# Performance work log

Hardware: AMD Instinct MI355X
Metric: run time of the kernel (lower is better)

The kernel has to match this reference:

```python
import jax
import jax.numpy as jnp
from jax import lax
import numpy as np

D_MODEL = 1024
BATCH = 32
SEQ = 2048
DEPTH = 4

GRID_W = 64
CTX_LEN = 256
EPS = 1e-6
NEG = -1e30
ROPE_THETA = 10000.0
Q_BLOCK = 128
CHUNK = 64

A_HEADS = 4
A_DK = 128
A_DV = 128
B_HEADS = 4
B_DQK = 64
B_DV = 128
B_CONV = 3
C_HEADS = 8
C_KV_HEADS = 2
C_DH = 64
D_HEADS = 4
D_Q_LORA = 256
D_KV_LORA = 128
D_NOPE = 128
D_ROPE = 64
D_DV = 128
N_BRANCH = 4
BRANCH_W = 512
D_FF = 4 * D_MODEL

KEY_COLS = (
    ('a_i', A_HEADS * A_DV),
    ('a_f_fwd', A_HEADS * A_DK),
    ('a_f_bwd', A_HEADS * A_DK),
    ('b_k', B_HEADS * B_DQK),
    ('b_v', B_HEADS * B_DV),
    ('b_gates', 4 * B_HEADS),
    ('c_k', C_KV_HEADS * C_DH),
    ('c_v', C_KV_HEADS * C_DH),
    ('d_ckv', D_KV_LORA),
    ('d_krope', D_ROPE),
)
QUERY_COLS = (
    ('a_q', A_HEADS * A_DK),
    ('a_g', A_HEADS * A_DV),
    ('b_q', B_HEADS * B_DQK),
    ('b_o', B_HEADS * B_DV),
    ('c_q', C_HEADS * C_DH),
    ('d_cq', D_Q_LORA),
    ('gates', N_BRANCH * D_MODEL),
)
KEY_WIDTH = sum(w for _, w in KEY_COLS)
IN_WIDTH = KEY_WIDTH + sum(w for _, w in QUERY_COLS)


def rms_norm(x, g):
    xf = x.astype(jnp.float32)
    y = xf * lax.rsqrt(jnp.mean(xf * xf, axis=-1, keepdims=True) + EPS)
    return (y * g.astype(jnp.float32)).astype(x.dtype)


def modulate(h, shift, scale):
    return h * (1.0 + scale) + shift


def split_cols(p, layout):
    sizes = [w for _, w in layout]
    parts = jnp.split(p, np.cumsum(sizes)[:-1].tolist(), axis=-1)
    return {name: part for (name, _), part in zip(layout, parts)}


def split_heads(x, h):
    return x.reshape(x.shape[0], x.shape[1], h, -1)


def to_heads(x, h):
    return split_heads(x, h).transpose(0, 2, 1, 3)


def from_heads(x):
    b, h, n, d = x.shape
    return x.transpose(0, 2, 1, 3).reshape(b, n, h * d)


def flip_time(t, rev):
    return jnp.flip(t, axis=2) if rev else t


def to_chunks(x):
    b, h, n = x.shape[:3]
    x = x.reshape(b, h, n // CHUNK, CHUNK, *x.shape[3:])
    return jnp.moveaxis(x, 2, 0)


def from_chunks(x):
    x = jnp.moveaxis(x, 0, 2)
    b, h, nc, l = x.shape[:4]
    return x.reshape(b, h, nc * l, *x.shape[4:])


def axial_rope_tables(row, col, rot_dim):
    quarter = rot_dim // 4
    inv_freq = ROPE_THETA ** (-jnp.arange(quarter, dtype=jnp.float32) / quarter)
    ang_r = row.astype(jnp.float32)[:, None] * inv_freq
    ang_c = col.astype(jnp.float32)[:, None] * inv_freq
    return (jnp.cos(ang_r)[:, None], jnp.sin(ang_r)[:, None], jnp.cos(ang_c)[:, None], jnp.sin(ang_c)[:, None])


def rope_rotate(x, cos, sin):
    x1, x2 = jnp.split(x, 2, axis=-1)
    return jnp.concatenate([x1 * cos - x2 * sin, x2 * cos + x1 * sin], axis=-1)


def rope_2d(x, tabs):
    cr, sr, cc, sc = tabs
    xr, xc = jnp.split(x, 2, axis=-1)
    return jnp.concatenate([rope_rotate(xr, cr, sr), rope_rotate(xc, cc, sc)], axis=-1).astype(x.dtype)


def block_attention(q, k, v, scale):
    b, nq, hk, g, dk = q.shape
    nb = nq // Q_BLOCK
    qb = q.reshape(b, nb, Q_BLOCK, hk, g, dk).transpose(1, 0, 2, 3, 4, 5)

    def one_block(qi):
        s = jnp.einsum('bqhgd,bmhd->bhgqm', qi, k, preferred_element_type=jnp.float32) * scale
        p = jax.nn.softmax(s, axis=-1)
        return jnp.einsum('bhgqm,bmhd->bqhgd', p.astype(v.dtype), v)

    out = lax.map(one_block, qb)
    return out.transpose(1, 0, 2, 3, 4, 5).reshape(b, nq, hk, g, v.shape[-1])


def short_conv(x, w):
    return lax.conv_general_dilated(x, w[:, None, :].astype(x.dtype), window_strides=(1,), padding='SAME',
                                    dimension_numbers=('NWC', 'WIO', 'NWC'), feature_group_count=x.shape[-1])


def hgrn2_gates(f_pre, lb):
    log_f = jnp.logaddexp(jnp.log(lb), jnp.log1p(-lb) + jax.nn.log_sigmoid(f_pre.astype(jnp.float32)))
    return to_heads(-jnp.expm1(log_f), A_HEADS), to_heads(log_f, A_HEADS)


def hgrn2_scan(q, k, v, log_f, s0):
    causal = jnp.tril(jnp.ones((CHUNK, CHUNK), dtype=bool))

    def step(s, inp):
        qc, kc, vc, lfc = inp
        bcum = jnp.cumsum(lfc, axis=2)
        rel = bcum[:, :, :, None, :] - bcum[:, :, None, :, :]
        decay = jnp.exp(jnp.where(causal[:, :, None], rel, NEG))
        a = jnp.einsum('bhtk,bhsk,bhtsk->bhts', qc, kc, decay)
        o = jnp.einsum('bhtk,bhkv->bhtv', qc * jnp.exp(bcum), s) + jnp.einsum('bhts,bhsv->bhtv', a, vc)
        blast = bcum[:, :, -1:, :]
        s_new = jnp.exp(blast[:, :, 0, :])[..., None] * s + jnp.einsum('bhsk,bhsv->bhkv', kc * jnp.exp(blast - bcum), vc)
        return s_new, o

    s_fin, o = lax.scan(step, s0, (to_chunks(q), to_chunks(k), to_chunks(v), to_chunks(log_f)))
    return from_chunks(o), s_fin


def hgrn2_final_state(k, v, log_f):
    bcum = jnp.cumsum(log_f, axis=2)
    return jnp.einsum('bhnk,bhnv->bhkv', k * jnp.exp(bcum[:, :, -1:, :] - bcum), v)


def hgrn2_mixer(lat, ctx, lb, norm_g, need_ctx_out):
    f32 = jnp.float32
    q_l = to_heads(jax.nn.silu(lat['a_q'].astype(f32)), A_HEADS)
    v_l = to_heads(lat['a_i'].astype(f32), A_HEADS)
    v_c = to_heads(ctx['a_i'].astype(f32), A_HEADS)
    q_c = to_heads(jax.nn.silu(ctx['a_q'].astype(f32)), A_HEADS) if need_ctx_out else None
    o_l, o_c = 0.0, 0.0
    for d, name in enumerate(('a_f_fwd', 'a_f_bwd')):
        rev = d == 1
        k_l, lf_l = hgrn2_gates(lat[name], lb[d])
        k_c, lf_c = hgrn2_gates(ctx[name], lb[d])
        if need_ctx_out:
            zero = jnp.zeros((v_c.shape[0], A_HEADS, A_DK, A_DV), f32)
            oc, s_ctx = hgrn2_scan(flip_time(q_c, rev), flip_time(k_c, rev), flip_time(v_c, rev),
                                   flip_time(lf_c, rev), zero)
            o_c = o_c + flip_time(oc, rev)
        else:
            s_ctx = hgrn2_final_state(flip_time(k_c, rev), flip_time(v_c, rev), flip_time(lf_c, rev))
        ol, _ = hgrn2_scan(flip_time(q_l, rev), flip_time(k_l, rev), flip_time(v_l, rev),
                           flip_time(lf_l, rev), s_ctx)
        o_l = o_l + flip_time(ol, rev)

    def readout(o, g):
        return (from_heads(rms_norm(o, norm_g)) * jax.nn.silu(g.astype(f32))).astype(g.dtype)

    return readout(o_l, lat['a_g']), (readout(o_c, ctx['a_g']) if need_ctx_out else None)


def mlstm_scan(q, k, v, ig, lf, state):
    causal = jnp.tril(jnp.ones((CHUNK, CHUNK), dtype=bool))

    def step(carry, inp):
        cmat, nvec, m = carry
        qc, kc, vc, igc, lfc = inp
        b = jnp.cumsum(lfc, axis=-1)
        dmat = jnp.where(causal, b[..., :, None] - b[..., None, :] + igc[..., None, :], NEG)
        inter = b + m[..., None]
        m_t = jnp.maximum(inter, jnp.max(dmat, axis=-1))
        w_inter = jnp.exp(inter - m_t)
        s = jnp.einsum('bhtk,bhsk->bhts', qc, kc) * jnp.exp(dmat - m_t[..., None])
        num = w_inter[..., None] * jnp.einsum('bhtk,bhkv->bhtv', qc, cmat) + jnp.einsum('bhts,bhsv->bhtv', s, vc)
        den = w_inter * jnp.einsum('bhtk,bhk->bht', qc, nvec) + jnp.sum(s, axis=-1)
        h = num / jnp.maximum(jnp.abs(den), jnp.exp(-m_t))[..., None]
        m_new = m_t[..., -1]
        dec = jnp.exp(b[..., -1] + m - m_new)
        wk = jnp.exp(b[..., -1:] - b + igc - m_new[..., None])
        c_new = dec[..., None, None] * cmat + jnp.einsum('bhs,bhsk,bhsv->bhkv', wk, kc, vc)
        n_new = dec[..., None] * nvec + jnp.einsum('bhs,bhsk->bhk', wk, kc)
        return (c_new, n_new, m_new), h

    fin, h = lax.scan(step, state, (to_chunks(q), to_chunks(k), to_chunks(v), to_chunks(ig), to_chunks(lf)))
    return from_chunks(h), fin


def mlstm_final_state(k, v, ig, lf):
    b = jnp.cumsum(lf, axis=-1)
    logw = b[..., -1:] - b + ig
    m = jnp.max(logw, axis=-1)
    w = jnp.exp(logw - m[..., None])
    return (jnp.einsum('bhn,bhnk,bhnv->bhkv', w, k, v), jnp.einsum('bhn,bhnk->bhk', w, k), m)


def mlstm_mixer(lat, ctx, gate_bias, conv_w, norm_g, need_ctx_out):
    f32 = jnp.float32

    def prep(side, with_q):
        b, n = side['b_v'].shape[:2]
        k = to_heads((jax.nn.silu(short_conv(side['b_k'], conv_w[1])) * B_DQK ** -0.5).astype(f32), B_HEADS)
        v = to_heads(side['b_v'].astype(f32), B_HEADS)
        q = to_heads(jax.nn.silu(short_conv(side['b_q'], conv_w[0])).astype(f32), B_HEADS) if with_q else None
        g = (side['b_gates'] + gate_bias).astype(f32).reshape(b, n, 4, B_HEADS).transpose(2, 0, 3, 1)
        return q, k, v, g

    q_l, k_l, v_l, g_l = prep(lat, True)
    q_c, k_c, v_c, g_c = prep(ctx, need_ctx_out)
    h_l, h_c = 0.0, 0.0
    for d in range(2):
        rev = d == 1
        ig_c, lf_c = g_c[2 * d], jax.nn.log_sigmoid(g_c[2 * d + 1])
        ig_l, lf_l = g_l[2 * d], jax.nn.log_sigmoid(g_l[2 * d + 1])
        if need_ctx_out:
            bsz = v_c.shape[0]
            zero = (jnp.zeros((bsz, B_HEADS, B_DQK, B_DV), f32), jnp.zeros((bsz, B_HEADS, B_DQK), f32),
                    jnp.full((bsz, B_HEADS), NEG, f32))
            hc, st = mlstm_scan(flip_time(q_c, rev), flip_time(k_c, rev), flip_time(v_c, rev),
                                flip_time(ig_c, rev), flip_time(lf_c, rev), zero)
            h_c = h_c + flip_time(hc, rev)
        else:
            st = mlstm_final_state(flip_time(k_c, rev), flip_time(v_c, rev), flip_time(ig_c, rev), flip_time(lf_c, rev))
        hl, _ = mlstm_scan(flip_time(q_l, rev), flip_time(k_l, rev), flip_time(v_l, rev),
                           flip_time(ig_l, rev), flip_time(lf_l, rev), st)
        h_l = h_l + flip_time(hl, rev)

    def readout(h, o):
        return (from_heads(rms_norm(h, norm_g)) * jax.nn.sigmoid(o.astype(f32))).astype(o.dtype)

    return readout(h_l, lat['b_o']), (readout(h_c, ctx['b_o']) if need_ctx_out else None)


def gqa_mixer(lat, ctx, q_g, k_g, tabs, need_ctx_out):
    grp = C_HEADS // C_KV_HEADS
    scale = C_DH ** -0.5

# ... rest of the reference not shown
```

## Files before the change

### kernel.hip

```cpp
#include <hip/hip_runtime.h>
#include <hip/hip_cooperative_groups.h>
#include <cstdio>
#include <cstdint>
namespace cg = cooperative_groups;

#ifndef PROBE
#define PROBE 0
#endif
#ifndef ONE_LAUNCH
#define ONE_LAUNCH 1
#endif

typedef unsigned short u16;
typedef short bf16x8 __attribute__((ext_vector_type(8)));
typedef short s16x4 __attribute__((ext_vector_type(4)));
typedef float f32x16 __attribute__((ext_vector_type(16)));
typedef float f32x2v __attribute__((ext_vector_type(2)));
typedef __bf16 bf16x2v __attribute__((ext_vector_type(2)));
#define DI __device__ __forceinline__
#define MFMA(a, b, c) __builtin_amdgcn_mfma_f32_32x32x16_bf16((a), (b), (c), 0, 0, 0)

constexpr int DM = 1024, NBATCH = 32, SEQ = 2048, CTXL = 256, DEPTH = 4, DFF = 4096;
constexpr int NG = 2, NB = 16, TPB = 2304, NTOK = NB * TPB;
constexpr int PS = 5376, NPC = 5328, INW = 9424;
constexpr int A_I = 0, A_FF = 512, A_FB = 1024, B_K = 1536, B_V = 1792, B_G = 2304, C_K = 2320, C_V = 2448,
              D_CKV = 2576, D_KR = 2704, A_Q = 2768, A_G = 3280, B_Q = 3792, B_O = 4048, C_Q = 4560, D_CQ = 5072;
constexpr float EPS = 1e-6f;
constexpr float LOG2E = 1.4426950408889634f;

constexpr size_t al256(size_t x) { return (x + 255) & ~(size_t)255; }
constexpr size_t OFF_WINT = 0;
constexpr size_t OFF_WGT = OFF_WINT + al256((size_t)PS * 1024 * 2);
constexpr size_t OFF_WBT = OFF_WGT + al256((size_t)4096 * 1024 * 2);
constexpr size_t OFF_WOT = OFF_WBT + al256((size_t)4 * 1024 * 512 * 2);
constexpr size_t OFF_W1T = OFF_WOT + al256((size_t)1024 * 1024 * 2);
constexpr size_t OFF_W2T = OFF_W1T + al256((size_t)4096 * 1024 * 2);
constexpr size_t OFF_WUQ = OFF_W2T + al256((size_t)1024 * 4096 * 2);
constexpr size_t OFF_WUK = OFF_WUQ + al256((size_t)768 * 256 * 2);
constexpr size_t OFF_WUV = OFF_WUK + al256((size_t)512 * 128 * 2);
constexpr size_t OFF_MOD = OFF_WUV + al256((size_t)512 * 128 * 2);
constexpr size_t OFF_LB = OFF_MOD + al256((size_t)4 * 33 * 6144 * 4);
constexpr size_t OFF_ROPE = OFF_LB + al256((size_t)4 * 2 * 512 * 4);
constexpr size_t OFF_CNT = OFF_ROPE + al256((size_t)2 * 64 * 16 * 4);
constexpr size_t OFF_BAR = OFF_CNT + 256;
constexpr size_t OFF_XC = OFF_BAR + al256(3456 * 4);
constexpr size_t OFF_XL = OFF_XC + al256((size_t)NBATCH * CTXL * DM * 2);
constexpr size_t OFF_P = OFF_XL + al256((size_t)NBATCH * SEQ * DM * 2);
constexpr size_t OFF_GB = OFF_P + al256((size_t)NTOK * PS * 2);
constexpr size_t OFF_KQ = OFF_GB + al256((size_t)NTOK * 16 * 4);
constexpr size_t OFF_H = OFF_KQ + al256((size_t)NTOK * 512 * 2);
constexpr size_t OFF_QD = OFF_H + al256((size_t)NTOK * 1024 * 2);
constexpr size_t OFF_KD = OFF_QD + al256((size_t)NTOK * 768 * 2);
constexpr size_t OFF_VD = OFF_KD + al256((size_t)NTOK * 768 * 2);
constexpr size_t OFF_OA = OFF_VD + al256((size_t)NTOK * 512 * 2);
constexpr size_t OFF_OB = OFF_OA + al256((size_t)2 * NTOK * 512 * 2);
constexpr size_t WS_NEED = OFF_OB + al256((size_t)2 * NTOK * 512 * 2);
constexpr int LDS_BYTES = 143360;
constexpr int LDSV = 69632;
constexpr int NTHR = 512;
constexpr size_t OFF_MF = OFF_QD;

struct Params {
  const float *x, *c, *ctx, *c_ctx, *w_ada, *b_ada, *g1, *g2, *w_in, *bgate, *lblog, *hnorm, *convw, *mnorm,
      *gqn, *gkn, *mqn, *mkvn, *wuq, *wuk, *wuv, *wbr, *wout, *wff1, *wff2, *gfin;
  float* out;
  char* ws;
};

DI int otid() { int t = threadIdx.x; asm volatile("" : "+v"(t)); return t; }
DI float bf2f(u16 v) { return __uint_as_float(((unsigned)v) << 16); }
DI unsigned pack2(float a, float b) {
  f32x2v v = {a, b};
  bf16x2v r = __builtin_convertvector(v, bf16x2v);
  return __builtin_bit_cast(unsigned, r);
}
DI u16 f2bf(float a) { return (u16)(pack2(a, 0.f) & 0xffffu); }
DI int crow(int reg, int h) { return (reg & 3) + 8 * (reg >> 2) + 4 * h; }
DI float sigmoidf_(float x) { return 1.f / (1.f + __expf(-x)); }
DI float siluf_(float x) { return x / (1.f + __expf(-x)); }
DI float ex2(float x) { return __builtin_amdgcn_exp2f(x); }
DI bf16x8 pack8(const f32x16& x, int s) {
  union { unsigned u[4]; bf16x8 v; } t;
  t.u[0] = pack2(x[8 * s + 0], x[8 * s + 1]);
  t.u[1] = pack2(x[8 * s + 2], x[8 * s + 3]);
  t.u[2] = pack2(x[8 * s + 4], x[8 * s + 5]);
  t.u[3] = pack2(x[8 * s + 6], x[8 * s + 7]);
  return t.v;
}
DI bf16x8 cat4(s16x4 lo, s16x4 hi) { return __builtin_shufflevector(lo, hi, 0, 1, 2, 3, 4, 5, 6, 7); }
DI float wave_sum(float v) {
#pragma unroll
  for (int d = 32; d >= 1; d >>= 1) v += __shfl_xor(v, d);
  return v;
}
DI void unpack8(const uint4& q, float* f) {
  f[0] = __uint_as_float(q.x << 16); f[1] = __uint_as_float(q.x & 0xffff0000u);
  f[2] = __uint_as_float(q.y << 16); f[3] = __uint_as_float(q.y & 0xffff0000u);
  f[4] = __uint_as_float(q.z << 16); f[5] = __uint_as_float(q.z & 0xffff0000u);
  f[6] = __uint_as_float(q.w << 16); f[7] = __uint_as_float(q.w & 0xffff0000u);
}
DI uint4 pack8f(const float* f) {
  uint4 q;
// ... 180 lines not shown
    for (int r = 0; r < 33; ++r) acc[r] = 0.f;
    const float* W = p.w_ada + (size_t)l * DM * 6144;
    for (int k0 = kh * 512; k0 < kh * 512 + 512; k0 += 32) {
      __syncthreads();
      for (int idx = tl; idx < 33 * 32; idx += 256) {
        int rr = idx >> 5, kk = idx & 31;
        float cv = rr < 32 ? p.c[rr * DM + k0 + kk] : p.c_ctx[k0 + kk];
        ssm[kh * 33 * 32 + idx] = cv / (1.f + expf(-cv));
      }
      __syncthreads();
#pragma unroll 4
      for (int kk = 0; kk < 32; ++kk) {
        float w = W[(size_t)(k0 + kk) * 6144 + j];
#pragma unroll
        for (int r = 0; r < 33; ++r) acc[r] += ssm[kh * 33 * 32 + r * 32 + kk] * w;
      }
    }
    __syncthreads();
    if (kh == 1) {
#pragma unroll
      for (int r = 0; r < 33; ++r) red[r * 256 + tl] = acc[r];
    }
    __syncthreads();
    if (kh == 0) {
      float bb = p.b_ada[l * 6144 + j];
      float* mod = (float*)(p.ws + OFF_MOD) + (size_t)l * 33 * 6144;
#pragma unroll
      for (int r = 0; r < 33; ++r) mod[r * 6144 + j] = acc[r] + red[r * 256 + tl] + bb;
    }
  }
  __syncthreads();
}

DI u16* wdst(const Params& p, int type, int sub, int n) {
  switch (type) {
    case 0: return n < NPC ? (u16*)(p.ws + OFF_WINT) + (size_t)n * 1024 : (u16*)(p.ws + OFF_WGT) + (size_t)(n - NPC) * 1024;
    case 1: return (u16*)(p.ws + OFF_WBT) + ((size_t)sub * 1024 + n) * 512;
    case 2: return (u16*)(p.ws + OFF_WOT) + (size_t)n * 1024;
    case 3: return (u16*)(p.ws + OFF_W1T) + (size_t)n * 1024;
    case 4: return (u16*)(p.ws + OFF_W2T) + (size_t)n * 4096;
    case 5: return (u16*)(p.ws + OFF_WUQ) + (size_t)n * 256;
    case 6: return (u16*)(p.ws + OFF_WUK) + (size_t)n * 128;
    default: return (u16*)(p.ws + OFF_WUV) + (size_t)n * 128;
  }
}
__device__ void phase_wconv(const Params& p, int l, char* lds) {
  float* tile = (float*)lds;
  const int tid = otid();
  {
    unsigned* z = (unsigned*)((u16*)(p.ws + OFF_WINT) + (size_t)NPC * 1024);
    for (int i = blockIdx.x * NTHR + tid; i < (PS - NPC) * 1024 / 2; i += gridDim.x * NTHR) z[i] = 0u;
  }
  constexpr int T0 = 16 * 148, T1 = T0 + 4 * 128, T2 = T1 + 256, T3 = T2 + 1024, T4 = T3 + 1024, T5 = T4 + 48, T6 = T5 + 16, T7 = T6 + 16;
  for (int it = blockIdx.x; it < T7; it += gridDim.x) {
    int type, sub = 0, K, N, kt, nt;
    const float* src;
    if (it < T0) { type = 0; K = 1024; N = INW; int q = it; kt = q / 148; nt = q % 148; src = p.w_in + (size_t)l * 1024 * INW; }
    else if (it < T1) { type = 1; K = 512; N = 1024; int q = it - T0; sub = q / 128; q %= 128; kt = q / 16; nt = q % 16; src = p.wbr + ((size_t)l * 4 + sub) * 512 * 1024; }
    else if (it < T2) { type = 2; K = 1024; N = 1024; int q = it - T1; kt = q / 16; nt = q % 16; src = p.wout + (size_t)l * 1024 * 1024; }
    else if (it < T3) { type = 3; K = 1024; N = 4096; int q = it - T2; kt = q / 64; nt = q % 64; src = p.wff1 + (size_t)l * 1024 * 4096; }
    else if (it < T4) { type = 4; K = 4096; N = 1024; int q = it - T3; kt = q / 16; nt = q % 16; src = p.wff2 + (size_t)l * 4096 * 1024; }
    else if (it < T5) { type = 5; K = 256; N = 768; int q = it - T4; kt = q / 12; nt = q % 12; src = p.wuq + (size_t)l * 256 * 768; }
    else if (it < T6) { type = 6; K = 128; N = 512; int q = it - T5; kt = q / 8; nt = q % 8; src = p.wuk + (size_t)l * 128 * 512; }
    else { type = 7; K = 128; N = 512; int q = it - T6; kt = q / 8; nt = q % 8; src = p.wuv + (size_t)l * 128 * 512; }
    (void)K;
    const int k0 = kt * 64, n0 = nt * 64;
    __syncthreads();
    {
      const int nn = tid & 63, ks = tid >> 6;
#pragma unroll 4
      for (int j = 0; j < 8; ++j) {
        int k = ks + 8 * j;
        tile[k * 65 + nn] = (n0 + nn < N) ? src[(size_t)(k0 + k) * N + n0 + nn] : 0.f;
      }
    }
    __syncthreads();
    {
      const int kp = tid & 31, nn = tid >> 5;
#pragma unroll 4
      for (int j = 0; j < 4; ++j) {
        int n = nn + 16 * j;
        if (n0 + n < N) {
          unsigned v = pack2(tile[(2 * kp) * 65 + n], tile[(2 * kp + 1) * 65 + n]);
          *(unsigned*)(wdst(p, type, sub, n0 + n) + k0 + 2 * kp) = v;
        }
      }
    }
  }
  __syncthreads();
}

DI void norm_token(const Params& p, int l, int g, int which, int tok, int lane, const float* gn, const float* mod, u16* H) {
  int mr; const u16* xr = xrow_ptr(p, g, tok, mr);
  const float* shift = mod + (size_t)mr * 6144 + (which == 0 ? 0 : 3) * DM;
  const float* scale = shift + DM;
  float4 v[4]; float ss = 0.f;
#pragma unroll
  for (int j = 0; j < 4; ++j) {
    const uint2 q = *(const uint2*)(xr + j * 256 + lane * 4);
    v[j].x = __uint_as_float(q.x << 16); v[j].y = __uint_as_float(q.x & 0xffff0000u); v[j].z = __uint_as_float(q.y << 16); v[j].w = __uint_as_float(q.y & 0xffff0000u);
    ss += v[j].x * v[j].x + v[j].y * v[j].y + v[j].z * v[j].z + v[j].w * v[j].w;
  }
  ss = wave_sum(ss);
  const float rstd = rsqrtf(ss * (1.f / DM) + EPS);
#pragma unroll
  for (int j = 0; j < 4; ++j) {
    int c = j * 256 + lane * 4;
    float4 gg = *(const float4*)(gn + c), sh = *(const float4*)(shift + c), sc = *(const float4*)(scale + c);
    float o0 = v[j].x * rstd * gg.x * (1.f + sc.x) + sh.x;
    float o1 = v[j].y * rstd * gg.y * (1.f + sc.y) + sh.y;
    float o2 = v[j].z * rstd * gg.z * (1.f + sc.z) + sh.z;
    float o3 = v[j].w * rstd * gg.w * (1.f + sc.w) + sh.w;
    uint2 o; o.x = pack2(o0, o1); o.y = pack2(o2, o3);
    *(uint2*)(H + (size_t)tok * DM + c) = o;
  }
}
__device__ void phase_norm(const Params& p, int l, int g, int which) {
// ... 452 lines not shown
  u16* QB = (u16*)lds;
  u16* KB = (u16*)(lds + 9216);
  u16* SM = (u16*)(lds + 18432);
  u16* KWT = (u16*)(lds + 27648);
  u16* VT = (u16*)(lds + 36864);
  float* vec = (float*)(lds + 55296);
  float *IG = vec, *LF = vec + 64, *BV = vec + 128, *UV = vec + 192, *MT = vec + 256, *WI = vec + 320, *WK = vec + 384,
        *DEN = vec + 448, *NV = vec + 512  , *SC = vec + 640, *BL2 = vec + 704, *UL2 = vec + 768, *EMT = vec + 832;
  const float bI = p.bgate[l * 16 + (2 * dir) * 4 + hd], bF = p.bgate[l * 16 + (2 * dir + 1) * 4 + hd];
  f32x16 C[2];
#pragma unroll
  for (int ft = 0; ft < 2; ++ft)
#pragma unroll
    for (int e = 0; e < 16; ++e) C[ft][e] = 0.f;
  float m = -1e30f;
  __syncthreads();
  if (tid < 128) NV[tid] = 0.f;
  int cur = 0;
  uint4 pk0, pk1, pq0, pq1, pv0, pv1, pv2, pv3; float pgI = 0.f, pgF = 0.f;
#define SCANB_TOK0(st_) (bl * TPB + ((st_) >= 4 ? CTXL : 0) + (dir ? ((st_) >= 4 ? 31 - ((st_) - 4) : 3 - (st_)) : ((st_) >= 4 ? (st_) - 4 : (st_))) * 64)
#define SCANB_LDKQ(j, K_, Q_) do { const int id = tid + 256 * (j), i = id >> 3, c8 = id & 7; \
      const u16* row = KQ + (size_t)(t0_ + (dir ? 63 - i : i)) * 512 + hd * 64 + c8 * 8; K_ = *(const uint4*)(row); Q_ = *(const uint4*)(row + 256); } while (0)
#define SCANB_LDV(j, V_) do { const int id = tid + 256 * (j), i = id >> 4, c16 = id & 15; \
      V_ = *(const uint4*)(P + (size_t)(t0_ + (dir ? 63 - i : i)) * PS + B_V + hd * 128 + c16 * 8); } while (0)
#define SCANB_PREFETCH(st_) do { const int t0_ = SCANB_TOK0(st_); \
    SCANB_LDKQ(0, pk0, pq0); SCANB_LDKQ(1, pk1, pq1); SCANB_LDV(0, pv0); SCANB_LDV(1, pv1); SCANB_LDV(2, pv2); SCANB_LDV(3, pv3); \
    if (tid < 64) { const int tok = t0_ + (dir ? 63 - tid : tid); pgI = Gb[(size_t)tok * 16 + (2 * dir) * 4 + hd]; pgF = Gb[(size_t)tok * 16 + (2 * dir + 1) * 4 + hd]; } } while (0)
#define SCANB_STKQ(j, K_, Q_) do { const int id = tid + 256 * (j), i = id >> 3, c8 = id & 7; \
      *(uint4*)(KB + i * 72 + c8 * 8) = K_; *(uint4*)(QB + i * 72 + c8 * 8) = Q_; } while (0)
#define SCANB_STV(j, V_) do { const int id = tid + 256 * (j), i = id >> 4, c16 = id & 15; const uint4 vq = V_; u16* dv = VT + (c16 * 8) * 72 + i; \
      dv[0 * 72] = (u16)(vq.x & 0xffff); dv[1 * 72] = (u16)(vq.x >> 16); dv[2 * 72] = (u16)(vq.y & 0xffff); dv[3 * 72] = (u16)(vq.y >> 16); \
      dv[4 * 72] = (u16)(vq.z & 0xffff); dv[5 * 72] = (u16)(vq.z >> 16); dv[6 * 72] = (u16)(vq.w & 0xffff); dv[7 * 72] = (u16)(vq.w >> 16); } while (0)
  SCANB_PREFETCH(0);
  if (vb == 1) { __syncthreads(); __syncthreads(); }
#pragma unroll 1
  for (int step = 0; step < 36; ++step) {
    const int tok0 = SCANB_TOK0(step);
    __syncthreads();
    SCANB_STKQ(0, pk0, pq0); SCANB_STKQ(1, pk1, pq1);
    SCANB_STV(0, pv0); SCANB_STV(1, pv1); SCANB_STV(2, pv2); SCANB_STV(3, pv3);
    if (tid < 64) {
      const int i = tid;
      const float gI = pgI + bI;
      const float gF = pgF + bF;
      const float lf = fminf(gF, 0.f) - log1pf(expf(-fabsf(gF)));
      float b = lf;
#pragma unroll
      for (int d = 1; d < 64; d <<= 1) { float t = __shfl_up(b, d); if (lane >= d) b += t; }
      const float u = gI - b;
      float pm = u;
#pragma unroll
      for (int d = 1; d < 64; d <<= 1) { float t = __shfl_up(pm, d); if (lane >= d) pm = fmaxf(pm, t); }
      const float mt = b + fmaxf(m, pm);
      const float wi = expf(b + m - mt);
      const float mnew = __shfl(mt, 63), b63 = __shfl(b, 63);
      const float dec = expf(b63 + m - mnew);
      const float wk = expf(b63 - b + gI - mnew);
      IG[i] = gI; LF[i] = lf; BV[i] = b; UV[i] = u; MT[i] = mt; WI[i] = wi; WK[i] = wk;
      BL2[i] = (b - mt) * LOG2E; UL2[i] = u * LOG2E; EMT[i] = expf(-mt);
      if (i == 0) { SC[0] = mnew; SC[1] = dec; }
    }
    __syncthreads();
    {
      const int tt = wid >> 1, st = wid & 1;
      f32x16 a16;
#pragma unroll
      for (int e = 0; e < 16; ++e) a16[e] = 0.f;
// ... 72 lines not shown
#pragma unroll
      for (int e = 0; e < 16; ++e) num[tt][e] *= WI[tt * 32 + crow(e, h)];
    bf16x8 bv[4];
#pragma unroll
    for (int ks = 0; ks < 4; ++ks) bv[ks] = *(const bf16x8*)(VT + (wid * 32 + r) * 72 + ks * 16 + h * 8);
#pragma unroll
    for (int ks = 0; ks < 4; ++ks)
#pragma unroll
      for (int tt = 0; tt < 2; ++tt) {
        bf16x8 a = *(const bf16x8*)(SM + (tt * 32 + r) * 72 + ks * 16 + h * 8);
        num[tt] = MFMA(a, bv[ks], num[tt]);
      }
#pragma unroll
    for (int tt = 0; tt < 2; ++tt)
#pragma unroll
      for (int e = 0; e < 16; ++e) {
        const int i = tt * 32 + crow(e, h);
        const int tok = tok0 + (dir ? 63 - i : i);
        Ob[(size_t)tok * 512 + hd * 128 + wid * 32 + r] = f2bf(num[tt][e] * DEN[i]);
      }
#pragma unroll
    for (int ft = 0; ft < 2; ++ft) {
#pragma unroll
      for (int e = 0; e < 16; ++e) C[ft][e] *= dec;
#pragma unroll
      for (int ks = 0; ks < 4; ++ks) {
        bf16x8 a = *(const bf16x8*)(KWT + (ft * 32 + r) * 72 + ks * 16 + h * 8);
        C[ft] = MFMA(a, bv[ks], C[ft]);
      }
    }
    m = mnew;
    cur ^= 1;
  }
  if (vb == 0) { __syncthreads(); __syncthreads(); }
#undef SCANB_PREFETCH
#undef SCANB_LDKQ
#undef SCANB_LDV
#undef SCANB_STKQ
#undef SCANB_STV
#undef SCANB_TOK0
}

__device__ void phase_mixers(const Params& p, int l, int g, char* lds, int cbase = 0, bool scans_only = false, bool a_only = false) {
  int* s_item = (int*)(lds + LDS_BYTES - 16);
  int* cnt = (int*)(p.ws + OFF_CNT) + cbase + (l * NG + g);
  const u16* P = (const u16*)(p.ws + OFF_P);
  const u16* Qd = (const u16*)(p.ws + OFF_QD);
  const u16* Kd = (const u16*)(p.ws + OFF_KD);
  const u16* Vd = (const u16*)(p.ws + OFF_VD);
  u16* Y = (u16*)((char*)p.out);
  const float* rc = (const float*)(p.ws + OFF_ROPE);
  constexpr int NSA = NB * 8, NSB = NB * 4;
  constexpr int ND_L = NB * 4 * 8, NC_L = NB * 2 * 32, ND_C = NB * 4, NC_C = NB * 2 * 4;
  constexpr int I1 = NSA, I2 = I1 + NSB, I3 = I2 + ND_L, I4 = I3 + NC_L, I5 = I4 + ND_C, I6 = I5 + NC_C;
  const float scC = 0.125f * LOG2E, scD = 0.07216878364870322f * LOG2E;
  while (true) {
    __syncthreads();
    if (otid() == 0) *s_item = atomicAdd(cnt, 1);
    __syncthreads();
    const int it = *s_item;
    if (it >= (a_only ? I1 : (scans_only ? I2 : (l == DEPTH - 1 ? I4 : I6)))) break;
    if (it < I1) scanA_unit(p, l, it, lds);
    else if (it < I2) scanB_unit(p, l, it - I1, lds);
    else {
      bool isD, isLat; int q;
      if (it < I3) { isD = true; isLat = true; q = it - I2; }
      else if (it < I4) { isD = false; isLat = true; q = it - I3; }
// ... 42 lines not shown
      float ss = 0.f;
#pragma unroll
      for (int e = 0; e < 8; ++e) { a[e] += b[e]; ss += a[e] * a[e]; }
      ss += __shfl_xor(ss, 1); ss += __shfl_xor(ss, 2); ss += __shfl_xor(ss, 4); ss += __shfl_xor(ss, 8);
      const float rstd = rsqrtf(ss * (1.f / 128.f) + EPS);
      const float* gn = (mix == 0 ? p.hnorm : p.mnorm) + l * 128 + (col & 127);
#pragma unroll
      for (int e = 0; e < 8; ++e) {
        float y = a[e] * rstd * gn[e];
        o[e] = y * (mix == 0 ? siluf_(gt[e]) : sigmoidf_(gt[e]));
      }
      *(uint4*)(Y + (size_t)tok * 2048 + mix * 512 + col) = pack8f(o);
    }
  }
}

struct EpiInproj {
  u16* P; float* Gb;
  DI bool operator()(f32x4 (&acc)[2][2][4][2], const pg8::UDesc& u, int wr, int wc, int fr, int fq) const {
    const int row0 = u.pm * 256 + wr * 64 + fr, col0 = u.pn * 256 + wc * 32 + 8 * fq;
    const bool gate = (u.pn == 9) && (wc == 0) && (fq < 2);
#pragma unroll
    for (int ai = 0; ai < 2; ++ai)
#pragma unroll
      for (int m = 0; m < 4; ++m) {
        const size_t row = (size_t)(row0 + ai * 128 + m * 16);
#pragma unroll
        for (int bj = 0; bj < 2; ++bj) *(uint4*)(P + row * PS + col0 + bj * 128) = pk8(acc[ai][bj][m][0], acc[ai][bj][m][1]);
        if (gate) { *(f32x4*)(Gb + row * 16 + 8 * fq) = acc[ai][0][m][0]; *(f32x4*)(Gb + row * 16 + 8 * fq + 4) = acc[ai][0][m][1]; }
      }
    return false;
  }
};
__device__ void phase_inproj(const Params& p, char* lds) {
  pg8::PlainSched S{p.ws + OFF_H, p.ws + OFF_WINT, 2048u, 2048u, 16, NTOK / 256, PS / 256, (int)gridDim.x, (int)blockIdx.x};
  EpiInproj E{(u16*)(p.ws + OFF_P), (float*)(p.ws + OFF_GB)};
  pg8::gemm_stream(( LAS unsigned char*)lds, S, E);
}

struct MlaSched {
  const char* P; const char* Wq; const char* Wk; const char* Wv; int G, c;
  DI bool next(int i, pg8::UDesc& u) const {
    const long L = (long)i * G + c; if (L >= (NTOK / 256) * 7) return false;
    const int pm = (int)(L / 7), j = (int)(L % 7);
    u.pm = pm; u.lda2 = PS * 2;
    if (j < 3) { u.tag = 0; u.pn = j; u.A = P + (size_t)pm * 256 * PS * 2 + D_CQ * 2; u.B = Wq + (size_t)j * 256 * 512; u.ldb2 = 512; u.nt = 4; }
    else if (j < 5) { u.tag = 1; u.pn = j - 3; u.A = P + (size_t)pm * 256 * PS * 2 + D_CKV * 2; u.B = Wk + (size_t)(j - 3) * 256 * 256; u.ldb2 = 256; u.nt = 2; }
    else { u.tag = 2; u.pn = j - 5; u.A = P + (size_t)pm * 256 * PS * 2 + D_CKV * 2; u.B = Wv + (size_t)(j - 5) * 256 * 256; u.ldb2 = 256; u.nt = 2; }
    return true;
  }
};
struct EpiMla {
  u16 *Qd, *Kd, *Vd;
  DI bool operator()(f32x4 (&acc)[2][2][4][2], const pg8::UDesc& u, int wr, int wc, int fr, int fq) const {
    const int row0 = u.pm * 256 + wr * 64 + fr, col0 = u.pn * 256 + wc * 32 + 8 * fq;
#pragma unroll
    for (int ai = 0; ai < 2; ++ai)
#pragma unroll
      for (int m = 0; m < 4; ++m) {
        const size_t row = (size_t)(row0 + ai * 128 + m * 16);
#pragma unroll
        for (int bj = 0; bj < 2; ++bj) {
          const int col = col0 + bj * 128;
          u16* dst = u.tag == 0 ? Qd + row * 768 + col : (u.tag == 1 ? Kd + row * 768 + (col >> 7) * 192 + (col & 127) : Vd + row * 512 + col);
          *(uint4*)dst = pk8(acc[ai][bj][m][0], acc[ai][bj][m][1]);
        }
      }
    return false;
  }
};
__device__ void phase_mlaup(const Params& p, char* lds) {
  MlaSched S{p.ws + OFF_P, p.ws + OFF_WUQ, p.ws + OFF_WUK, p.ws + OFF_WUV, (int)gridDim.x, (int)blockIdx.x};
  EpiMla E{(u16*)(p.ws + OFF_QD), (u16*)(p.ws + OFF_KD), (u16*)(p.ws + OFF_VD)};
  pg8::gemm_stream((LAS unsigned char*)lds, S, E);
}

struct EpiGate {
  u16* Gt;
  DI bool operator()(f32x4 (&acc)[2][2][4][2], const pg8::UDesc& u, int wr, int wc, int fr, int fq) const {
    const int row0 = u.pm * 256 + wr * 64 + fr, col0 = u.pn * 256 + wc * 32 + 8 * fq;
#pragma unroll
    for (int ai = 0; ai < 2; ++ai)
#pragma unroll
      for (int m = 0; m < 4; ++m) {
        const size_t row = (size_t)(row0 + ai * 128 + m * 16);
#pragma unroll
        for (int bj = 0; bj < 2; ++bj) {
          f32x4 a = acc[ai][bj][m][0], b = acc[ai][bj][m][1];
#pragma unroll
          for (int e = 0; e < 4; ++e) { a[e] = fmaxf(sigmoidf_(a[e]), 1e-30f); b[e] = fmaxf(sigmoidf_(b[e]), 1e-30f); }
          *(uint4*)(Gt + row * 4096 + col0 + bj * 128) = pk8(a, b);
        }
      }
    return false;
  }
};
__device__ void phase_gate(const Params& p, char* lds, int lat_only) {
  pg8::PlainSched S{p.ws + OFF_H, p.ws + OFF_WGT, 2048u, 2048u, 16, NTOK / 256, 16, (int)gridDim.x, (int)blockIdx.x, lat_only};
  EpiGate E{(u16*)(p.ws + OFF_P)};
  pg8::gemm_stream((LAS unsigned char*)lds, S, E);
}

struct BranchSched {
  const char* Y; const char* Wb; int G, c, lat_only;
  DI bool next(int i, pg8::UDesc& u) const {
    int pm, pn; if (!pg8::tile_order((long)(i >> 2) * G + c, lat_only ? NTOK / 256 - NB : NTOK / 256, 4, pm, pn)) return false;
    if (lat_only) pm = pm + (pm >> 3) + 1;
    const int r = i & 3;
    u.pm = pm; u.pn = pn; u.tag = r; u.lda2 = 4096; u.ldb2 = 1024; u.nt = 8;
    u.A = Y + (size_t)pm * 256 * 4096 + r * 1024; u.B = Wb + ((size_t)r * 1024 + pn * 256) * 1024;
    return true;
  }
};
struct EpiBranch {
  const u16* Gt; u16* Mg;
  DI bool operator()(f32x4 (&acc)[2][2][4][2], const pg8::UDesc& u, int wr, int wc, int fr, int fq) const {
    const int row0 = u.pm * 256 + wr * 64 + fr, col0 = u.pn * 256 + wc * 32 + 8 * fq, r = u.tag;
#pragma unroll
    for (int ai = 0; ai < 2; ++ai)
#pragma unroll
      for (int m = 0; m < 4; ++m) {
        const size_t row = (size_t)(row0 + ai * 128 + m * 16);
#pragma unroll
        for (int bj = 0; bj < 2; ++bj) {
          const int col = col0 + bj * 128;
          float gv[8];
          unpack8(*(const uint4*)(Gt + row * 4096 + r * 1024 + col), gv);
          if (r < 3) {
            float gn[8];
            unpack8(*(const uint4*)(Gt + row * 4096 + (r + 1) * 1024 + col), gn);
#pragma unroll
            for (int e = 0; e < 4; ++e) {
              acc[ai][bj][m][0][e] *= gv[e] * __builtin_amdgcn_rcpf(gn[e]);
              acc[ai][bj][m][1][e] *= gv[4 + e] * __builtin_amdgcn_rcpf(gn[4 + e]);
            }
          } else {
            f32x4 a = acc[ai][bj][m][0], b = acc[ai][bj][m][1];
#pragma unroll
            for (int e = 0; e < 4; ++e) { a[e] *= gv[e]; b[e] *= gv[4 + e]; }
            *(uint4*)(Mg + row * 1024 + col) = pk8(a, b);
          }
        }
      }
    return r < 3;
  }
};
__device__ void phase_branch(const Params& p, char* lds, int lat_only) {
  BranchSched S{(const char*)p.out, p.ws + OFF_WBT, (int)gridDim.x, (int)blockIdx.x, lat_only};
  EpiBranch E{(const u16*)(p.ws + OFF_P), (u16*)(p.ws + OFF_OA)};
  pg8::gemm_stream((LAS unsigned char*)lds, S, E);
}

struct EpiResid {
  const Params* pp; const float* mod; int g, gidx; float* dummy;
  DI bool operator()(f32x4 (&acc)[2][2][4][2], const pg8::UDesc& u, int wr, int wc, int fr, int fq) const {
    int mr; u16* xb = xrow_ptr(*pp, g, u.pm * 256, mr);
    if (dummy) xb = (u16*)dummy + (size_t)u.pm * 256 * DM;
    const float* gate = mod + (size_t)mr * 6144 + gidx * DM;
    const int row0 = wr * 64 + fr, col0 = u.pn * 256 + wc * 32 + 8 * fq;
    f32x4 gv[2][2];
#pragma unroll
    for (int bj = 0; bj < 2; ++bj) { gv[bj][0] = *(const f32x4*)(gate + col0 + bj * 128); gv[bj][1] = *(const f32x4*)(gate + col0 + bj * 128 + 4); }
#pragma unroll
    for (int ai = 0; ai < 2; ++ai)
#pragma unroll
      for (int m = 0; m < 4; ++m) {
        u16* xr = xb + (size_t)(row0 + ai * 128 + m * 16) * DM + col0;
#pragma unroll
        for (int bj = 0; bj < 2; ++bj) {
          float xv[8];
          unpack8(*(const uint4*)(xr + bj * 128), xv);
          f32x4 x0 = {xv[0], xv[1], xv[2], xv[3]}, x1 = {xv[4], xv[5], xv[6], xv[7]};
          x0 += gv[bj][0] * acc[ai][bj][m][0]; x1 += gv[bj][1] * acc[ai][bj][m][1];
          *(uint4*)(xr + bj * 128) = pk8(x0, x1);
        }
      }
    return false;
  }
};
__device__ void phase_resid_gemm(const Params& p, int l, int g, const char* A, const char* W, int K, int gidx, char* lds, float* dummy = nullptr) {
  pg8::PlainSched S{A, W, (unsigned)K * 2u, (unsigned)K * 2u, K / 64, NTOK / 256, 4, (int)gridDim.x, (int)blockIdx.x, (l == DEPTH - 1) ? 1 : 0};
  EpiResid E{&p, (const float*)(p.ws + OFF_MOD) + (size_t)l * 33 * 6144, g, gidx, dummy};
  pg8::gemm_stream((LAS unsigned char*)lds, S, E);
}

struct EpiFF1 {
  u16* Hid;
  DI bool operator()(f32x4 (&acc)[2][2][4][2], const pg8::UDesc& u, int wr, int wc, int fr, int fq) const {
    const int row0 = u.pm * 256 + wr * 64 + fr, col0 = u.pn * 256 + wc * 32 + 8 * fq;
#pragma unroll
    for (int ai = 0; ai < 2; ++ai)
#pragma unroll
      for (int m = 0; m < 4; ++m) {
        const size_t row = (size_t)(row0 + ai * 128 + m * 16);
#pragma unroll
        for (int bj = 0; bj < 2; ++bj) {
          f32x4 a = acc[ai][bj][m][0], b = acc[ai][bj][m][1];
#pragma unroll
          for (int e = 0; e < 4; ++e) { float t = fmaxf(a[e], 0.f); a[e] = t * t; t = fmaxf(b[e], 0.f); b[e] = t * t; }
          *(uint4*)(Hid + row * DFF + col0 + bj * 128) = pk8(a, b);
        }
      }
    return false;
  }
};
__device__ void phase_ff1(const Params& p, char* lds, int lat_only) {
  pg8::PlainSched S{p.ws + OFF_H, p.ws + OFF_W1T, 2048u, 2048u, 16, NTOK / 256, 16, (int)gridDim.x, (int)blockIdx.x, lat_only};
  EpiFF1 E{(u16*)(p.ws + OFF_P)};
  pg8::gemm_stream((LAS unsigned char*)lds, S, E);
}

__device__ void phase_final(const Params& p) {
  const int tid = otid(), lane = tid & 63, wid = tid >> 6;
  for (int tok = blockIdx.x * 8 + wid; tok < NBATCH * SEQ; tok += gridDim.x * 8) {
    float* xr = p.out + (size_t)tok * DM;
    const u16* xs = (const u16*)(p.ws + OFF_XL) + (size_t)tok * DM;
    float4 v[4]; float ss = 0.f;
#pragma unroll
    for (int j = 0; j < 4; ++j) {
      const uint2 q = *(const uint2*)(xs + j * 256 + lane * 4);
      v[j].x = __uint_as_float(q.x << 16); v[j].y = __uint_as_float(q.x & 0xffff0000u); v[j].z = __uint_as_float(q.y << 16); v[j].w = __uint_as_float(q.y & 0xffff0000u);
      ss += v[j].x * v[j].x + v[j].y * v[j].y + v[j].z * v[j].z + v[j].w * v[j].w;
    }
    ss = wave_sum(ss);
    const float rstd = rsqrtf(ss * (1.f / DM) + EPS);
#pragma unroll
    for (int j = 0; j < 4; ++j) {
      int c = j * 256 + lane * 4;
      float4 gg = *(const float4*)(p.gfin + c);
      float4 o = {v[j].x * rstd * gg.x, v[j].y * rstd * gg.y, v[j].z * rstd * gg.z, v[j].w * rstd * gg.w};
      *(float4*)(xr + c) = o;
    }
  }
}

#define XB_TMO      128
#define XB_XCNT(j)  (256  + 64 * (j))
#define XB_XSUB(j)  (1280 + 64 * (j))
#define XB_XGEN(j)  (2304 + 64 * (j))
#define XB_TOP      3328
// ... 35 lines not shown
    const unsigned old = xb_add(&bar[XB_XSUB(b.x)], 1u);
    const unsigned gen = old / nloc;
    if (old + 1u == (gen + 1u) * nloc) {
      __builtin_amdgcn_fence(__ATOMIC_RELEASE, "agent");
      asm volatile("s_waitcnt vmcnt(0)" ::: "memory");
      const unsigned og = xb_add(&bar[XB_TOP], 1u);
      const unsigned tg = og / nx;
      if (og + 1u == (tg + 1u) * nx) xb_add(&bar[XB_TOPGEN], 1u);
      else XB_SPIN(xb_ld(&bar[XB_TOPGEN]) == tg, bar);
      __builtin_amdgcn_fence(__ATOMIC_ACQUIRE, "agent");
      xb_add(&bar[XB_XGEN(b.x)], 1u);
      asm volatile("s_waitcnt vmcnt(0)" ::: "memory");
    } else {
      XB_SPIN(xb_ld(&bar[XB_XGEN(b.x)]) == gen, bar);
      __builtin_amdgcn_fence(__ATOMIC_ACQUIRE, "agent");
      asm volatile("s_waitcnt vmcnt(0)" ::: "memory");
    }
  }
  __syncthreads();
}

constexpr int NSUB = 12;
constexpr int NPHASE = 1 + DEPTH * NG * NSUB + 1;

__global__ void __launch_bounds__(512) mega(Params p, int ph_lo, int ph_hi) {
  extern __shared__ __attribute__((aligned(16))) char lds[];
  volatile __attribute__((address_space(3))) unsigned* st = (volatile __attribute__((address_space(3))) unsigned*)(lds + LDS_BYTES - 32);
  if (threadIdx.x < 2) st[threadIdx.x] = 0u;
  __syncthreads();
  XcdBarrier xb{};
  if (ph_hi - ph_lo > 1) xb = xcd_barrier_post((unsigned*)(p.ws + OFF_BAR), st);
#define GSYNC() xcd_barrier(xb)
  for (int ph = ph_lo; ph < ph_hi; ++ph) {
    if (ph > 0 && ph < NPHASE - 1 && ((ph - 1) % NSUB) == 0 && (((ph - 1) / NSUB) % NG) != 0) continue;
    if (ph == 0) phase_prep(p, lds);
    else if (ph == NPHASE - 1) phase_final(p);
    else {
      const int q = ph - 1, lg = q / NSUB, sub = q % NSUB, l = lg / NG, g = lg % NG;
      switch (sub) {
        case 0: if (g == 0) for (int rep = 0; rep < ((PROBE & 128) ? 2 : 1); ++rep) phase_wconv(p, l, lds); if (lg == 0) phase_norm(p, l, g, 0); break;
        case 1: for (int rep = 0; rep < ((PROBE & 2) ? 2 : 1); ++rep) { if (rep) GSYNC(); phase_inproj(p, lds); } break;
        case 2: phase_tokprep(p, l); break;
        case 3: phase_mlaup(p, lds); break;
        case 4: phase_mixers(p, l, g, lds); if (PROBE & 1) { GSYNC(); phase_mixers(p, l, g, lds, 8); } if (PROBE & 4) { GSYNC(); phase_mixers(p, l, g, lds, 8, true); } if (PROBE & 16) { GSYNC(); phase_mixers(p, l, g, lds, 8, true, true); } break;
        case 5: for (int rep = 0; rep < ((PROBE & 8) ? 2 : 1); ++rep) { if (rep) GSYNC(); phase_readout(p, l); } break;
        case 6: for (int rep = 0; rep < ((PROBE & 2) ? 2 : 1); ++rep) { if (rep) GSYNC(); phase_gate(p, lds, l == DEPTH - 1); } break;
        case 7: for (int rep = 0; rep < ((PROBE & 32) ? 2 : 1); ++rep) { if (rep) GSYNC(); phase_branch(p, lds, l == DEPTH - 1); } break;
        case 8: for (int rep = 0; rep < ((PROBE & 64) ? 2 : 1); ++rep) { if (rep) GSYNC(); phase_resid_gemm(p, l, g, p.ws + OFF_OA, p.ws + OFF_WOT, DM, 2, lds, rep ? (float*)((char*)p.out) : nullptr); } break;
        case 9: for (int rep = 0; rep < ((PROBE & 8) ? 2 : 1); ++rep) { if (rep) GSYNC(); phase_norm(p, l, g, 1); } break;
        case 10: for (int rep = 0; rep < ((PROBE & 2) ? 2 : 1); ++rep) { if (rep) GSYNC(); phase_ff1(p, lds, l == DEPTH - 1); } break;
        default: for (int rep = 0; rep < ((PROBE & 64) ? 2 : 1); ++rep) { if (rep) GSYNC(); phase_resid_gemm(p, l, g, p.ws + OFF_P, p.ws + OFF_W2T, DFF, 5, lds, rep ? (float*)((char*)p.out) : nullptr); } if (lg + 1 < DEPTH * NG) phase_norm_dyn(p, (lg + 1) / NG, (lg + 1) % NG, (int*)(p.ws + OFF_CNT) + 16 + lg); break;
      }
    }
    if (ph + 1 < ph_hi) { if (ph == ph_lo) cg::this_grid().sync(); else GSYNC(); }
  }
}

extern "C" void kernel_launch(void* const* d_in, const int* in_sizes, int n_in, void* d_out, int out_size, void* d_ws,
                              size_t ws_size, hipStream_t stream) {
  static int grid_blocks = 0;
  if (!grid_blocks) {
    int dev = 0, cus = 0, per_cu = 0;
    (void)hipGetDevice(&dev);
    (void)hipDeviceGetAttribute(&cus, hipDeviceAttributeMultiprocessorCount, dev);
    (void)hipFuncSetAttribute((const void*)mega, hipFuncAttributeMaxDynamicSharedMemorySize, LDS_BYTES);
    (void)hipOccupancyMaxActiveBlocksPerMultiprocessor(&per_cu, mega, NTHR, LDS_BYTES);
    if (per_cu < 1) per_cu = 1;
    if (per_cu > 1) per_cu = 1;
    grid_blocks = cus * per_cu;
  }
  if (ws_size < WS_NEED) { fprintf(stderr, "workspace too small: %zu < %zu\n", ws_size, (size_t)WS_NEED); }
  Params p{};
  const float** pf = (const float**)&p;
  for (int i = 0; i < 26; ++i) pf[i] = (const float*)d_in[i];
  p.out = (float*)d_out;
  p.ws = (char*)d_ws;
  (void)hipMemsetAsync((char*)d_ws + OFF_CNT, 0, 256 + 3456 * 4, stream);
#if ONE_LAUNCH
  int lo = 0, hi = NPHASE;
  void* args[] = {&p, &lo, &hi};
  hipError_t e = hipLaunchCooperativeKernel((void*)mega, dim3(grid_blocks), dim3(NTHR), args, LDS_BYTES, stream);
  if (e != hipSuccess) fprintf(stderr, "cooperative launch failed: %s (grid %d)\n", hipGetErrorString(e), grid_blocks);
#else
  for (int ph = 0; ph < NPHASE; ++ph) mega<<<grid_blocks, NTHR, LDS_BYTES, stream>>>(p, ph, ph + 1);
// ... 3 lines not shown
```

Baseline: 24.07 ms.

## Double-buffer converted weights and prefetch next layer's conversion during branch phase

Adds a second workspace copy of the bf16-transposed weights, selected by layer parity, so the next layer's weights can be converted while the current layer still uses its own. Layer 0 conversion moves into the prep phase. Later layers are converted after the branch GEMM of group 0 using an atomic work counter, so blocks that finish early pick up conversion tiles. This removes the dedicated grid-wide conversion phase at the start of each layer. It also drops the paired __syncthreads calls that padded the mLSTM scan for mismatched block roles. The cost is roughly twice the weight workspace and conversion traffic competing with the branch phase.

```diff
diff --git a/kernel.hip b/kernel.hip
--- a/kernel.hip
+++ b/kernel.hip
@@ -54,7 +54,8 @@
 constexpr size_t OFF_VD = OFF_KD + al256((size_t)NTOK * 768 * 2);
 constexpr size_t OFF_OA = OFF_VD + al256((size_t)NTOK * 512 * 2);
 constexpr size_t OFF_OB = OFF_OA + al256((size_t)2 * NTOK * 512 * 2);
-constexpr size_t WS_NEED = OFF_OB + al256((size_t)2 * NTOK * 512 * 2);
+constexpr size_t OFF_W2ND = OFF_OB + al256((size_t)2 * NTOK * 512 * 2);
+constexpr size_t WS_NEED = OFF_W2ND + (OFF_MOD - OFF_WINT);
 constexpr int LDS_BYTES = 143360;
 constexpr int LDSV = 69632;
 constexpr int NTHR = 512;
@@ -68,6 +69,7 @@
 };
 
 DI int otid() { int t = threadIdx.x; asm volatile("" : "+v"(t)); return t; }
+DI char* wsel(const Params& p, int l) { return p.ws + ((l & 1) ? OFF_W2ND : (size_t)0); }
 DI float bf2f(u16 v) { return __uint_as_float(((unsigned)v) << 16); }
 DI unsigned pack2(float a, float b) {
   f32x2v v = {a, b};
@@ -314,27 +316,33 @@
   __syncthreads();
 }
 
-DI u16* wdst(const Params& p, int type, int sub, int n) {
+DI u16* wdst(char* wb, int type, int sub, int n) {
   switch (type) {
-    case 0: return n < NPC ? (u16*)(p.ws + OFF_WINT) + (size_t)n * 1024 : (u16*)(p.ws + OFF_WGT) + (size_t)(n - NPC) * 1024;
-    case 1: return (u16*)(p.ws + OFF_WBT) + ((size_t)sub * 1024 + n) * 512;
-    case 2: return (u16*)(p.ws + OFF_WOT) + (size_t)n * 1024;
-    case 3: return (u16*)(p.ws + OFF_W1T) + (size_t)n * 1024;
-    case 4: return (u16*)(p.ws + OFF_W2T) + (size_t)n * 4096;
-    case 5: return (u16*)(p.ws + OFF_WUQ) + (size_t)n * 256;
-    case 6: return (u16*)(p.ws + OFF_WUK) + (size_t)n * 128;
-    default: return (u16*)(p.ws + OFF_WUV) + (size_t)n * 128;
-  }
-}
-__device__ void phase_wconv(const Params& p, int l, char* lds) {
+    case 0: return n < NPC ? (u16*)(wb + OFF_WINT) + (size_t)n * 1024 : (u16*)(wb + OFF_WGT) + (size_t)(n - NPC) * 1024;
+    case 1: return (u16*)(wb + OFF_WBT) + ((size_t)sub * 1024 + n) * 512;
+    case 2: return (u16*)(wb + OFF_WOT) + (size_t)n * 1024;
+    case 3: return (u16*)(wb + OFF_W1T) + (size_t)n * 1024;
+    case 4: return (u16*)(wb + OFF_W2T) + (size_t)n * 4096;
+    case 5: return (u16*)(wb + OFF_WUQ) + (size_t)n * 256;
+    case 6: return (u16*)(wb + OFF_WUK) + (size_t)n * 128;
+    default: return (u16*)(wb + OFF_WUV) + (size_t)n * 128;
+  }
+}
+__device__ void phase_wconv(const Params& p, int l, char* lds, int* cnt = nullptr) {
+  char* wb = wsel(p, l);
+  int* s_item = (int*)(lds + LDS_BYTES - 16);
   float* tile = (float*)lds;
   const int tid = otid();
   {
-    unsigned* z = (unsigned*)((u16*)(p.ws + OFF_WINT) + (size_t)NPC * 1024);
+    unsigned* z = (unsigned*)((u16*)(wb + OFF_WINT) + (size_t)NPC * 1024);
     for (int i = blockIdx.x * NTHR + tid; i < (PS - NPC) * 1024 / 2; i += gridDim.x * NTHR) z[i] = 0u;
   }
   constexpr int T0 = 16 * 148, T1 = T0 + 4 * 128, T2 = T1 + 256, T3 = T2 + 1024, T4 = T3 + 1024, T5 = T4 + 48, T6 = T5 + 16, T7 = T6 + 16;
-  for (int it = blockIdx.x; it < T7; it += gridDim.x) {
+  for (int itk = 0;; ++itk) {
+    int it;
+    if (cnt) { __syncthreads(); if (tid == 0) *s_item = atomicAdd(cnt, 1); __syncthreads(); it = *s_item; }
+    else it = blockIdx.x + itk * gridDim.x;
+    if (it >= T7) break;
     int type, sub = 0, K, N, kt, nt;
     const float* src;
     if (it < T0) { type = 0; K = 1024; N = INW; int q = it; kt = q / 148; nt = q % 148; src = p.w_in + (size_t)l * 1024 * INW; }
@@ -364,7 +372,7 @@
         int n = nn + 16 * j;
         if (n0 + n < N) {
           unsigned v = pack2(tile[(2 * kp) * 65 + n], tile[(2 * kp + 1) * 65 + n]);
-          *(unsigned*)(wdst(p, type, sub, n0 + n) + k0 + 2 * kp) = v;
+          *(unsigned*)(wdst(wb, type, sub, n0 + n) + k0 + 2 * kp) = v;
         }
       }
     }
@@ -883,7 +891,6 @@
       dv[0 * 72] = (u16)(vq.x & 0xffff); dv[1 * 72] = (u16)(vq.x >> 16); dv[2 * 72] = (u16)(vq.y & 0xffff); dv[3 * 72] = (u16)(vq.y >> 16); \
       dv[4 * 72] = (u16)(vq.z & 0xffff); dv[5 * 72] = (u16)(vq.z >> 16); dv[6 * 72] = (u16)(vq.w & 0xffff); dv[7 * 72] = (u16)(vq.w >> 16); } while (0)
   SCANB_PREFETCH(0);
-  if (vb == 1) { __syncthreads(); __syncthreads(); }
 #pragma unroll 1
   for (int step = 0; step < 36; ++step) {
     const int tok0 = SCANB_TOK0(step);
@@ -1022,7 +1029,6 @@
     m = mnew;
     cur ^= 1;
   }
-  if (vb == 0) { __syncthreads(); __syncthreads(); }
 #undef SCANB_PREFETCH
 #undef SCANB_LDKQ
 #undef SCANB_LDV
@@ -1131,8 +1137,8 @@
     return false;
   }
 };
-__device__ void phase_inproj(const Params& p, char* lds) {
-  pg8::PlainSched S{p.ws + OFF_H, p.ws + OFF_WINT, 2048u, 2048u, 16, NTOK / 256, PS / 256, (int)gridDim.x, (int)blockIdx.x};
+__device__ void phase_inproj(const Params& p, int l, char* lds) {
+  pg8::PlainSched S{p.ws + OFF_H, wsel(p, l) + OFF_WINT, 2048u, 2048u, 16, NTOK / 256, PS / 256, (int)gridDim.x, (int)blockIdx.x};
   EpiInproj E{(u16*)(p.ws + OFF_P), (float*)(p.ws + OFF_GB)};
   pg8::gemm_stream(( LAS unsigned char*)lds, S, E);
 }
@@ -1168,8 +1174,8 @@
     return false;
   }
 };
-__device__ void phase_mlaup(const Params& p, char* lds) {
-  MlaSched S{p.ws + OFF_P, p.ws + OFF_WUQ, p.ws + OFF_WUK, p.ws + OFF_WUV, (int)gridDim.x, (int)blockIdx.x};
+__device__ void phase_mlaup(const Params& p, int l, char* lds) {
+  MlaSched S{p.ws + OFF_P, wsel(p, l) + OFF_WUQ, wsel(p, l) + OFF_WUK, wsel(p, l) + OFF_WUV, (int)gridDim.x, (int)blockIdx.x};
   EpiMla E{(u16*)(p.ws + OFF_QD), (u16*)(p.ws + OFF_KD), (u16*)(p.ws + OFF_VD)};
   pg8::gemm_stream((LAS unsigned char*)lds, S, E);
 }
@@ -1194,8 +1200,8 @@
     return false;
   }
 };
-__device__ void phase_gate(const Params& p, char* lds, int lat_only) {
-  pg8::PlainSched S{p.ws + OFF_H, p.ws + OFF_WGT, 2048u, 2048u, 16, NTOK / 256, 16, (int)gridDim.x, (int)blockIdx.x, lat_only};
+__device__ void phase_gate(const Params& p, int l, char* lds, int lat_only) {
+  pg8::PlainSched S{p.ws + OFF_H, wsel(p, l) + OFF_WGT, 2048u, 2048u, 16, NTOK / 256, 16, (int)gridDim.x, (int)blockIdx.x, lat_only};
   EpiGate E{(u16*)(p.ws + OFF_P)};
   pg8::gemm_stream((LAS unsigned char*)lds, S, E);
 }
@@ -1244,8 +1250,8 @@
     return r < 3;
   }
 };
-__device__ void phase_branch(const Params& p, char* lds, int lat_only) {
-  BranchSched S{(const char*)p.out, p.ws + OFF_WBT, (int)gridDim.x, (int)blockIdx.x, lat_only};
+__device__ void phase_branch(const Params& p, int l, char* lds, int lat_only) {
+  BranchSched S{(const char*)p.out, wsel(p, l) + OFF_WBT, (int)gridDim.x, (int)blockIdx.x, lat_only};
   EpiBranch E{(const u16*)(p.ws + OFF_P), (u16*)(p.ws + OFF_OA)};
   pg8::gemm_stream((LAS unsigned char*)lds, S, E);
 }
@@ -1303,8 +1309,8 @@
     return false;
   }
 };
-__device__ void phase_ff1(const Params& p, char* lds, int lat_only) {
-  pg8::PlainSched S{p.ws + OFF_H, p.ws + OFF_W1T, 2048u, 2048u, 16, NTOK / 256, 16, (int)gridDim.x, (int)blockIdx.x, lat_only};
+__device__ void phase_ff1(const Params& p, int l, char* lds, int lat_only) {
+  pg8::PlainSched S{p.ws + OFF_H, wsel(p, l) + OFF_W1T, 2048u, 2048u, 16, NTOK / 256, 16, (int)gridDim.x, (int)blockIdx.x, lat_only};
   EpiFF1 E{(u16*)(p.ws + OFF_P)};
   pg8::gemm_stream((LAS unsigned char*)lds, S, E);
 }
@@ -1406,24 +1412,24 @@
   if (ph_hi - ph_lo > 1) xb = xcd_barrier_post((unsigned*)(p.ws + OFF_BAR), st);
 #define GSYNC() xcd_barrier(xb)
   for (int ph = ph_lo; ph < ph_hi; ++ph) {
-    if (ph > 0 && ph < NPHASE - 1 && ((ph - 1) % NSUB) == 0 && (((ph - 1) / NSUB) % NG) != 0) continue;
-    if (ph == 0) phase_prep(p, lds);
+    if (ph > 0 && ph < NPHASE - 1 && ((ph - 1) % NSUB) == 0 && ((ph - 1) / NSUB) != 0) continue;
+    if (ph == 0) { phase_prep(p, lds); phase_wconv(p, 0, lds); }
     else if (ph == NPHASE - 1) phase_final(p);
     else {
       const int q = ph - 1, lg = q / NSUB, sub = q % NSUB, l = lg / NG, g = lg % NG;
       switch (sub) {
-        case 0: if (g == 0) for (int rep = 0; rep < ((PROBE & 128) ? 2 : 1); ++rep) phase_wconv(p, l, lds); if (lg == 0) phase_norm(p, l, g, 0); break;
-        case 1: for (int rep = 0; rep < ((PROBE & 2) ? 2 : 1); ++rep) { if (rep) GSYNC(); phase_inproj(p, lds); } break;
+        case 0: if (lg == 0) phase_norm(p, l, g, 0); break;
+        case 1: for (int rep = 0; rep < ((PROBE & 2) ? 2 : 1); ++rep) { if (rep) GSYNC(); phase_inproj(p, l, lds); } break;
         case 2: phase_tokprep(p, l); break;
-        case 3: phase_mlaup(p, lds); break;
+        case 3: phase_mlaup(p, l, lds); break;
         case 4: phase_mixers(p, l, g, lds); if (PROBE & 1) { GSYNC(); phase_mixers(p, l, g, lds, 8); } if (PROBE & 4) { GSYNC(); phase_mixers(p, l, g, lds, 8, true); } if (PROBE & 16) { GSYNC(); phase_mixers(p, l, g, lds, 8, true, true); } break;
         case 5: for (int rep = 0; rep < ((PROBE & 8) ? 2 : 1); ++rep) { if (rep) GSYNC(); phase_readout(p, l); } break;
-        case 6: for (int rep = 0; rep < ((PROBE & 2) ? 2 : 1); ++rep) { if (rep) GSYNC(); phase_gate(p, lds, l == DEPTH - 1); } break;
-        case 7: for (int rep = 0; rep < ((PROBE & 32) ? 2 : 1); ++rep) { if (rep) GSYNC(); phase_branch(p, lds, l == DEPTH - 1); } break;
-        case 8: for (int rep = 0; rep < ((PROBE & 64) ? 2 : 1); ++rep) { if (rep) GSYNC(); phase_resid_gemm(p, l, g, p.ws + OFF_OA, p.ws + OFF_WOT, DM, 2, lds, rep ? (float*)((char*)p.out) : nullptr); } break;
+        case 6: for (int rep = 0; rep < ((PROBE & 2) ? 2 : 1); ++rep) { if (rep) GSYNC(); phase_gate(p, l, lds, l == DEPTH - 1); } break;
+        case 7: for (int rep = 0; rep < ((PROBE & 32) ? 2 : 1); ++rep) { if (rep) GSYNC(); phase_branch(p, l, lds, l == DEPTH - 1); } if (g == 0 && l + 1 < DEPTH) phase_wconv(p, l + 1, lds, (int*)(p.ws + OFF_CNT) + 24 + l); break;
+        case 8: for (int rep = 0; rep < ((PROBE & 64) ? 2 : 1); ++rep) { if (rep) GSYNC(); phase_resid_gemm(p, l, g, p.ws + OFF_OA, wsel(p, l) + OFF_WOT, DM, 2, lds, rep ? (float*)((char*)p.out) : nullptr); } break;
         case 9: for (int rep = 0; rep < ((PROBE & 8) ? 2 : 1); ++rep) { if (rep) GSYNC(); phase_norm(p, l, g, 1); } break;
-        case 10: for (int rep = 0; rep < ((PROBE & 2) ? 2 : 1); ++rep) { if (rep) GSYNC(); phase_ff1(p, lds, l == DEPTH - 1); } break;
-        default: for (int rep = 0; rep < ((PROBE & 64) ? 2 : 1); ++rep) { if (rep) GSYNC(); phase_resid_gemm(p, l, g, p.ws + OFF_P, p.ws + OFF_W2T, DFF, 5, lds, rep ? (float*)((char*)p.out) : nullptr); } if (lg + 1 < DEPTH * NG) phase_norm_dyn(p, (lg + 1) / NG, (lg + 1) % NG, (int*)(p.ws + OFF_CNT) + 16 + lg); break;
+        case 10: for (int rep = 0; rep < ((PROBE & 2) ? 2 : 1); ++rep) { if (rep) GSYNC(); phase_ff1(p, l, lds, l == DEPTH - 1); } break;
+        default: for (int rep = 0; rep < ((PROBE & 64) ? 2 : 1); ++rep) { if (rep) GSYNC(); phase_resid_gemm(p, l, g, p.ws + OFF_P, wsel(p, l) + OFF_W2T, DFF, 5, lds, rep ? (float*)((char*)p.out) : nullptr); } if (lg + 1 < DEPTH * NG) phase_norm_dyn(p, (lg + 1) / NG, (lg + 1) % NG, (int*)(p.ws + OFF_CNT) + 16 + lg); break;
       }
     }
     if (ph + 1 < ph_hi) { if (ph == ph_lo) cg::this_grid().sync(); else GSYNC(); }
```

Result: no change. 23.83 ms (-1.0%).
